# Kernel optimization log

Measured on AMD Instinct MI355X. Metric: run time of the kernel, lower is better.

## Reference

```python
"""One layer of a hybrid diffusion / flow-matching backbone over latent tokens, with the context as an un-noised prefix.

Inputs:  x (BATCH, SEQ, D_MODEL) noisy latent tokens (flattened GRID_W-wide grid),
         c (BATCH, D_MODEL) conditioning vector, ctx (BATCH, CTX_LEN, D_MODEL) context tokens,
         c_ctx (D_MODEL,) learned modulation vector for context tokens, plus per-layer weights.
Output:  (BATCH, SEQ, D_MODEL) final-RMSNormed latent stream.

Per layer: adaLN(c) -> RMSNorm -> one combined input projection -> parallel branches
[A: 2-D neighbourhood attention (learned 2-D relative position bias) over the latent grid plus all context keys;
 B: chunked spatial-gating MLP with a full 128x128 position-mixing matrix per channel group]
-> per-branch projection to D_MODEL -> per-channel sigmoid-gated sum -> output projection -> gated residual;
then adaLN -> RMSNorm -> PEER product-key single-neuron expert FFN -> gated residual. Final RMSNorm.
"""
import jax, jax.numpy as jnp
from jax import lax

D_MODEL = 1024
BATCH = 16
SEQ = 2048
DEPTH = 1

CTX_LEN = 256
GRID_W = 64
NA_HEADS = 8
HEAD_DIM = 64
NA_WIDTH = NA_HEADS * HEAD_DIM
NA_WIN_ROWS = 8
NA_WIN_COLS = 16
GM_GROUPS = 8
GM_CHUNK = 128
GM_WIDTH = D_MODEL // 2
GM_GROUP_DIM = GM_WIDTH // GM_GROUPS
PEER_HEADS = 8
PEER_N_KEYS = 128
PEER_EXPERTS = PEER_N_KEYS * PEER_N_KEYS
PEER_TOPK = 16
PEER_QDIM = 256
PEER_HALF = PEER_QDIM // 2
PEER_BLOCK = 128
ADA_CHUNKS = 6
EPS = 1e-6
NEG_INF = -1e30
IN_SPLITS = (NA_WIDTH, 2 * NA_WIDTH, 3 * NA_WIDTH, 3 * NA_WIDTH + GM_WIDTH,
             3 * NA_WIDTH + 2 * GM_WIDTH, 3 * NA_WIDTH + 2 * GM_WIDTH + D_MODEL)
IN_COLS = 3 * NA_WIDTH + 2 * GM_WIDTH + 2 * D_MODEL


def rmsnorm(x, g):
    xf = x.astype(jnp.float32)
    y = xf * lax.rsqrt(jnp.mean(xf * xf, axis=-1, keepdims=True) + EPS)
    return (y * g.astype(jnp.float32)).astype(x.dtype)


def layernorm(x, g):
    xf = x.astype(jnp.float32)
    xc = xf - jnp.mean(xf, axis=-1, keepdims=True)
    y = xc * lax.rsqrt(jnp.mean(xc * xc, axis=-1, keepdims=True) + EPS)
    return (y * g.astype(jnp.float32)).astype(x.dtype)


def modulate(h, shift, scale):
    return h * (1 + scale) + shift


def heads(z):
    return z.reshape(z.shape[:-1] + (NA_HEADS, HEAD_DIM))


def neighborhood_attention(q, k, v, k_ctx, v_ctx, rpb):
    """q,k,v: (B, S, H, Dh) latent; k_ctx, v_ctx: (B, C, H, Dh); rpb: (H, 2*NA_WIN_ROWS-1, 2*NA_WIN_COLS-1).
    Each latent query attends, in one softmax, to its clamped kh x NA_WIN_COLS grid window
    (with relative position bias) and to all context keys (no bias). Returns (B, S, NA_WIDTH)."""
    B, S = q.shape[0], q.shape[1]
    rows = S // GRID_W
    kh = min(NA_WIN_ROWS, rows)
    band = kh * GRID_W
    scale = HEAD_DIM ** -0.5
    qg = q.reshape(B, rows, GRID_W, NA_HEADS, HEAD_DIM)
    kg = k.reshape(B, rows, GRID_W, NA_HEADS, HEAD_DIM)
    vg = v.reshape(B, rows, GRID_W, NA_HEADS, HEAD_DIM)
    col = jnp.arange(GRID_W)
    col_start = jnp.clip(col - NA_WIN_COLS // 2, 0, GRID_W - NA_WIN_COLS)
    col_in = (col[None, :] >= col_start[:, None]) & (col[None, :] < col_start[:, None] + NA_WIN_COLS)
    band_mask = jnp.broadcast_to(col_in[:, None, :], (GRID_W, kh, GRID_W)).reshape(GRID_W, band)
    dc_idx = jnp.clip(col[None, :] - col[:, None] + NA_WIN_COLS - 1, 0, 2 * NA_WIN_COLS - 2)

    def row_step(r):
        rs = jnp.clip(r - NA_WIN_ROWS // 2, 0, rows - kh)
        q_r = lax.dynamic_index_in_dim(qg, r, axis=1, keepdims=False)
        k_b = lax.dynamic_slice_in_dim(kg, rs, kh, axis=1).reshape(B, band, NA_HEADS, HEAD_DIM)
        v_b = lax.dynamic_slice_in_dim(vg, rs, kh, axis=1).reshape(B, band, NA_HEADS, HEAD_DIM)
        dr_idx = rs + jnp.arange(kh) - r + NA_WIN_ROWS - 1
        bias = rpb[:, dr_idx][:, :, dc_idx]
        bias = bias.transpose(0, 2, 1, 3).reshape(NA_HEADS, GRID_W, band).astype(jnp.float32)
        s_loc = jnp.einsum('bqhd,bkhd->bhqk', q_r, k_b).astype(jnp.float32) * scale + bias
        s_loc = jnp.where(band_mask, s_loc, NEG_INF)
        s_ctx = jnp.einsum('bqhd,bchd->bhqc', q_r, k_ctx).astype(jnp.float32) * scale
        p = jax.nn.softmax(jnp.concatenate([s_loc, s_ctx], axis=-1), axis=-1).astype(v.dtype)
        return (jnp.einsum('bhqk,bkhd->bqhd', p[..., :band], v_b)
                + jnp.einsum('bhqc,bchd->bqhd', p[..., band:], v_ctx))

    o = lax.map(row_step, jnp.arange(rows))
    return jnp.moveaxis(o, 0, 1).reshape(B, S, NA_WIDTH)


def context_attention(q, k, v):
    """Context queries attend to all context keys (no position). (B, C, H, Dh) -> (B, C, NA_WIDTH)."""
    s = jnp.einsum('bqhd,bkhd->bhqk', q, k).astype(jnp.float32) * (HEAD_DIM ** -0.5)
    p = jax.nn.softmax(s, axis=-1).astype(v.dtype)
    o = jnp.einsum('bhqk,bkhd->bqhd', p, v)
    return o.reshape(o.shape[0], o.shape[1], NA_WIDTH)


def spatial_gating(gu, gv, ln_g, ws, bs):
    """gMLP spatial gating unit over chunks of GM_CHUNK positions: u * (W_s norm(v) + b),
    one full (bidirectional) W_s per channel group. gu, gv: (B, L, GM_WIDTH)."""
    B, L, _ = gv.shape
    n = L // GM_CHUNK
    u = jax.nn.gelu(gu)
    vn = layernorm(jax.nn.gelu(gv), ln_g)
    vg = vn.reshape(B, n, GM_CHUNK, GM_GROUPS, GM_GROUP_DIM)
    mixed = jnp.einsum('gpq,bnqgd->bnpgd', ws, vg) + bs.T[:, :, None]
    return u * mixed.reshape(B, L, GM_WIDTH)


def merge_branches(y_a, y_b, ga, gb, w_pa, w_pb, w_out):
    m = jax.nn.sigmoid(ga) * (y_a @ w_pa) + jax.nn.sigmoid(gb) * (y_b @ w_pb)
    return m @ w_out


def peer_ffn(h, wq, sub_keys, expert_u, expert_v):
    """PEER: per head, product-key retrieval of PEER_TOPK single-neuron experts out of PEER_N_KEYS^2;
    output = sum_heads sum_e g_e * gelu(u_e . x) * v_e. h: (B, L, D)."""
    B, L, D = h.shape
    blocks = h.reshape(B * L // PEER_BLOCK, PEER_BLOCK, D)

    def block(xb):
        q = (xb @ wq).reshape(PEER_BLOCK, PEER_HEADS, 2, PEER_HALF)
        s = jnp.einsum('thpd,hpkd->thpk', q, sub_keys).astype(jnp.float32)
        s_top, i_top = lax.top_k(s, PEER_TOPK)
        cand_s = (s_top[:, :, 0, :, None] + s_top[:, :, 1, None, :]).reshape(PEER_BLOCK, PEER_HEADS, PEER_TOPK * PEER_TOPK)
        cand_i = (i_top[:, :, 0, :, None] * PEER_N_KEYS + i_top[:, :, 1, None, :]).reshape(PEER_BLOCK, PEER_HEADS, PEER_TOPK * PEER_TOPK)
        best_s, best_pos = lax.top_k(cand_s, PEER_TOPK)
        experts = jnp.take_along_axis(cand_i, best_pos, axis=-1)
        g = jax.nn.softmax(best_s, axis=-1)
        act = jax.nn.gelu(jnp.einsum('thkd,td->thk', expert_u[experts], xb).astype(jnp.float32))
        wgt = (g * act).astype(xb.dtype)
        return jnp.einsum('thk,thkd->td', wgt, expert_v[experts])

    return lax.map(block, blocks).reshape(B, L, D)


def setup_inputs(seed: int = 0) -> dict:
    key = jax.random.key(seed)
    ks = jax.random.split(key, 21)
    nrm = jax.random.normal
    return {
        'x': nrm(ks[0], (BATCH, SEQ, D_MODEL), jnp.float32),
        'c': nrm(ks[1], (BATCH, D_MODEL), jnp.float32),
        'ctx': nrm(ks[2], (BATCH, CTX_LEN, D_MODEL), jnp.float32),
        'c_ctx': nrm(ks[3], (D_MODEL,), jnp.float32),
        'ada_w': nrm(ks[4], (DEPTH, D_MODEL, ADA_CHUNKS * D_MODEL), jnp.float32) * (0.3 * D_MODEL ** -0.5),
        'ada_b': nrm(ks[5], (DEPTH, ADA_CHUNKS * D_MODEL), jnp.float32) * 0.02,
        'norm1_g': 1.0 + 0.01 * nrm(ks[6], (DEPTH, D_MODEL), jnp.float32),
        'norm2_g': 1.0 + 0.01 * nrm(ks[7], (DEPTH, D_MODEL), jnp.float32),
        'w_in': nrm(ks[8], (DEPTH, D_MODEL, IN_COLS), jnp.float32) * D_MODEL ** -0.5,
        'na_rpb': nrm(ks[9], (DEPTH, NA_HEADS, 2 * NA_WIN_ROWS - 1, 2 * NA_WIN_COLS - 1), jnp.float32) * 0.1,
        'gm_ln_g': 1.0 + 0.01 * nrm(ks[10], (DEPTH, GM_WIDTH), jnp.float32),
        'gm_ws': nrm(ks[11], (DEPTH, GM_GROUPS, GM_CHUNK, GM_CHUNK), jnp.float32) * GM_CHUNK ** -0.5,
        'gm_bs': 1.0 + 0.02 * nrm(ks[12], (DEPTH, GM_GROUPS, GM_CHUNK), jnp.float32),
        'w_proj_a': nrm(ks[13], (DEPTH, NA_WIDTH, D_MODEL), jnp.float32) * NA_WIDTH ** -0.5,
        'w_proj_b': nrm(ks[14], (DEPTH, GM_WIDTH, D_MODEL), jnp.float32) * GM_WIDTH ** -0.5,
        'w_out': nrm(ks[15], (DEPTH, D_MODEL, D_MODEL), jnp.float32) * D_MODEL ** -0.5,
        'peer_wq': nrm(ks[16], (DEPTH, D_MODEL, PEER_HEADS * PEER_QDIM), jnp.float32) * D_MODEL ** -0.5,
        'peer_keys': nrm(ks[17], (DEPTH, PEER_HEADS, 2, PEER_N_KEYS, PEER_HALF), jnp.float32) * PEER_HALF ** -0.5,
        'peer_u': nrm(ks[18], (DEPTH, PEER_EXPERTS, D_MODEL), jnp.float32) * D_MODEL ** -0.5,
        'peer_v': nrm(ks[19], (DEPTH, PEER_EXPERTS, D_MODEL), jnp.float32) * 0.5,
        'final_g': 1.0 + 0.01 * nrm(ks[20], (D_MODEL,), jnp.float32),
    }


def reference(x, c, ctx, c_ctx, ada_w, ada_b, norm1_g, norm2_g, w_in, na_rpb, gm_ln_g, gm_ws, gm_bs,
              w_proj_a, w_proj_b, w_out, peer_wq, peer_keys, peer_u, peer_v, final_g):
    for layer in range(DEPTH):
        last = layer == DEPTH - 1
        sh1, sc1, g1, sh2, sc2, g2 = jnp.split(
            (jax.nn.silu(c) @ ada_w[layer] + ada_b[layer])[:, None, :], ADA_CHUNKS, axis=-1)
        csh1, csc1, cg1, csh2, csc2, cg2 = jnp.split(
            jax.nn.silu(c_ctx) @ ada_w[layer] + ada_b[layer], ADA_CHUNKS, axis=-1)
        w = w_in[layer]
        h = modulate(rmsnorm(x, norm1_g[layer]), sh1, sc1)
        hc = modulate(rmsnorm(ctx, norm1_g[layer]), csh1, csc1)
        q, k, v, gu, gv, ga, gb = jnp.split(h @ w, IN_SPLITS, axis=-1)
        if last:
            k_c, v_c = jnp.split(hc @ w[:, NA_WIDTH:3 * NA_WIDTH], 2, axis=-1)
        else:
            qc, k_c, v_c, guc, gvc, gac, gbc = jnp.split(hc @ w, IN_SPLITS, axis=-1)
        y_a = neighborhood_attention(heads(q), heads(k), heads(v), heads(k_c), heads(v_c), na_rpb[layer])
        y_b = spatial_gating(gu, gv, gm_ln_g[layer], gm_ws[layer], gm_bs[layer])
        x = x + g1 * merge_branches(y_a, y_b, ga, gb, w_proj_a[layer], w_proj_b[layer], w_out[layer])
        h2 = modulate(rmsnorm(x, norm2_g[layer]), sh2, sc2)
        x = x + g2 * peer_ffn(h2, peer_wq[layer], peer_keys[layer], peer_u[layer], peer_v[layer])
        if not last:
            yc_a = context_attention(heads(qc), heads(k_c), heads(v_c))
            yc_b = spatial_gating(guc, gvc, gm_ln_g[layer], gm_ws[layer], gm_bs[layer])
            ctx = ctx + cg1 * merge_branches(yc_a, yc_b, gac, gbc, w_proj_a[layer], w_proj_b[layer], w_out[layer])
            hc2 = modulate(rmsnorm(ctx, norm2_g[layer]), csh2, csc2)
            ctx = ctx + cg2 * peer_ffn(hc2, peer_wq[layer], peer_keys[layer], peer_u[layer], peer_v[layer])
    return rmsnorm(x, final_g)
```

## Files before the change

### kernel.hip

```cpp
#include <hip/hip_runtime.h>
#include <hip/hip_cooperative_groups.h>
#include <cstdio>
namespace cg = cooperative_groups;

#define LAS __attribute__((address_space(3)))
typedef _Float16 h16;
typedef _Float16 h16x2 __attribute__((ext_vector_type(2)));
typedef _Float16 h16x4 __attribute__((ext_vector_type(4)));
typedef _Float16 h16x8 __attribute__((ext_vector_type(8)));
typedef float f32x4 __attribute__((ext_vector_type(4)));
typedef float f32x2 __attribute__((ext_vector_type(2)));
typedef int i32x4 __attribute__((ext_vector_type(4)));
typedef int i32x2 __attribute__((ext_vector_type(2)));

constexpr int NTOK = 32768, DM = 1024, NCTXT = 4096, INC = 4608, SEQ = 2048, CTXL = 256;
constexpr int LDS_BYTES = 144 * 1024;
#ifndef REP_SEL
#define REP_SEL 1
#endif
#ifndef REP_GATH
#define REP_GATH 1
#endif
#ifndef REP_P3
#define REP_P3 1
#endif

constexpr size_t al256(size_t x) { return (x + 255) & ~(size_t)255; }
constexpr size_t OFF_WINT = 0;
constexpr size_t OFF_WPAT = OFF_WINT + (size_t)INC * DM * 2;
constexpr size_t OFF_WPBT = OFF_WPAT + (size_t)1024 * 512 * 2;
constexpr size_t OFF_WOUTT = OFF_WPBT + (size_t)1024 * 512 * 2;
constexpr size_t OFF_WQT = OFF_WOUTT + (size_t)1024 * 1024 * 2;
constexpr size_t OFF_BD = OFF_WQT + (size_t)2048 * 1024 * 2;
constexpr size_t OFF_U16 = OFF_BD + (size_t)2048 * 256 * 2;
constexpr size_t OFF_V16 = OFF_U16 + (size_t)16384 * 1024 * 2;
constexpr size_t OFF_WS16 = OFF_V16 + (size_t)16384 * 1024 * 2;
constexpr size_t OFF_MODP = OFF_WS16 + (size_t)8 * 128 * 128 * 2;
constexpr size_t OFF_MOD = OFF_MODP + (size_t)16 * 17 * 6144 * 4;
constexpr size_t OFF_R1 = al256(OFF_MOD + (size_t)17 * 6144 * 4);
constexpr size_t OFF_QB = OFF_R1 + (size_t)NTOK * DM * 2;
constexpr size_t OFF_KB = OFF_QB + (size_t)NTOK * 512 * 2;
constexpr size_t OFF_VT = OFF_KB + (size_t)NTOK * 512 * 2;
constexpr size_t OFF_GUV = OFF_VT + (size_t)NTOK * 512 * 2;
constexpr size_t OFF_GATES = OFF_GUV + (size_t)NTOK * 1024 * 2;
constexpr size_t OFF_MM = OFF_GATES + (size_t)NTOK * 2048 * 2;
constexpr size_t OFF_BAR = OFF_MM + (size_t)NTOK * DM * 2;
constexpr size_t WS_END = OFF_BAR + 256;
constexpr size_t OFF_U8 = OFF_U16;
constexpr size_t OFF_USC = OFF_V16;
constexpr size_t OFF_V8 = OFF_V16;
constexpr size_t OFF_VSC = OFF_V16 + (size_t)16384 * 1024;
constexpr size_t OFF_M1 = OFF_QB;
constexpr size_t OFF_SC16 = OFF_QB;
constexpr size_t OFF_Q16 = OFF_GATES;
constexpr size_t OFF_HC = OFF_MM;
constexpr size_t OFF_KC = OFF_HC + (size_t)NCTXT * DM * 2;
constexpr size_t OFF_VCT = OFF_KC + (size_t)NCTXT * 512 * 2;
static_assert(OFF_M1 + (size_t)NTOK * DM * 4 <= OFF_GATES, "m1 alias");
static_assert(WS_END <= (size_t)512 * 1024 * 1024, "workspace");

struct Params {
    const float* in[21];
    float* out;
    unsigned char* ws;
};
enum { I_X = 0, I_C, I_CTX, I_CCTX, I_ADAW, I_ADAB, I_N1G, I_N2G, I_WIN, I_RPB, I_LNG, I_GMWS, I_GMBS, I_WPA, I_WPB, I_WOUT, I_WQ, I_KEYS, I_PU, I_PV, I_FG };

__device__ __forceinline__ int launder(int x) { asm volatile("" : "+v"(x)); return x; }
__device__ __forceinline__ int fresh_tid() { int t = threadIdx.x; asm volatile("" : "+v"(t)); return t; }

__device__ __forceinline__ float sigmoidf_(float x) { return __builtin_amdgcn_rcpf(1.0f + __expf(-x)); }
__device__ __forceinline__ float gelu_tanh(float x) {
    const float t = 0.7978845608028654f * (x + 0.044715f * x * x * x);
    return x * __builtin_amdgcn_rcpf(1.0f + __expf(-2.0f * t));
}
__device__ __forceinline__ float silu_(float x) { return x * __builtin_amdgcn_rcpf(1.0f + __expf(-x)); }
__device__ __forceinline__ float wave_sum(float v) {
#pragma unroll
    for (int o = 32; o > 0; o >>= 1) v += __shfl_xor(v, o);
    return v;
}
__device__ __forceinline__ h16x8 pack8(f32x4 a, f32x4 b) {
    h16x8 o;
    o[0] = (h16)a[0]; o[1] = (h16)a[1]; o[2] = (h16)a[2]; o[3] = (h16)a[3];
    o[4] = (h16)b[0]; o[5] = (h16)b[1]; o[6] = (h16)b[2]; o[7] = (h16)b[3];
    return o;
}


__device__ __forceinline__ void grid_bar(unsigned* ctr, unsigned& epoch, unsigned nblk) {
    __syncthreads();
    epoch += 1u;
    if (threadIdx.x == 0) {
        __builtin_amdgcn_fence(__ATOMIC_RELEASE, "agent");
        asm volatile("s_waitcnt vmcnt(0)" ::: "memory");
        __hip_atomic_fetch_add(ctr, 1u, __ATOMIC_RELAXED, __HIP_MEMORY_SCOPE_AGENT);
        const unsigned target = epoch * nblk;
        unsigned spins = 0;
        while (__hip_atomic_load(ctr, __ATOMIC_RELAXED, __HIP_MEMORY_SCOPE_AGENT) < target) { __builtin_amdgcn_s_sleep(2); if (++spins > (1u << 24)) break; }
        __builtin_amdgcn_fence(__ATOMIC_ACQUIRE, "agent");
        asm volatile("s_waitcnt vmcnt(0)" ::: "memory");
    }
    __syncthreads();
}

namespace pg8 {
constexpr int BM = 256, BK = 64, HALF = 128, HTB = HALF * BK * 2, STAGE_BYTES = 8 * HTB, NXCD = 8, WGM = 8;
__device__ __forceinline__ int lds_byte(int r, int c) { const int st = (r >> 4) * 2 + (c >> 5), rr = r & 15, cc = c & 31, ob = rr * 64 + cc * 2; return st * 1024 + (ob ^ (((ob >> 9) & 1) << 5)); }
__device__ __forceinline__ void stage_rc(int b, int& R, int& C) { const int st = b / 1024, sb = b % 1024, swz = sb ^ (((sb >> 9) & 1) << 5); R = (st >> 1) * 16 + swz / 64; C = (st & 1) * 32 + (swz % 64) / 2; }
__device__ __forceinline__ int perm32(int rho) { const int n = rho >> 4, i = rho & 15; return 8 * (i >> 2) + 4 * n + (i & 3); }

struct Unit { int pm, pn; };
struct Gemm { const void* A; const void* Bt; int lda, ldb, M, N, K, a_pn_bytes; };

struct StaticOrder {
    int nM, nN, nwg, G, c;
    __device__ void init(int M, int N, int G_, int c_) { nM = M / BM; nN = N / BM; nwg = nM * nN; G = G_; c = c_; }
    __device__ bool next(int i, Unit& u) const {
        const long L = (long)i * G + c; if (L >= nwg) return false;
        int wgid = (int)L; { const int q = nwg / NXCD, r = nwg % NXCD, xcd = wgid % NXCD, off = wgid / NXCD; wgid = (xcd < r ? xcd * (q + 1) : r * (q + 1) + (xcd - r) * q) + off; }
        const int nig = WGM * nN, gid = wgid / nig, fm = gid * WGM, gsz = (nM - fm) < WGM ? (nM - fm) : WGM;
        u.pm = fm + ((wgid % nig) % gsz); u.pn = (wgid % nig) / gsz; return true;
    }
};

template <class Epi>
__device__ __forceinline__ void gemm_phase(LAS unsigned char* lds, const Gemm g, const StaticOrder& S, const Epi& E) {
    const int tid = fresh_tid(), wid = __builtin_amdgcn_readfirstlane(tid >> 6), lane = tid & 63, wr = wid >> 2, wc = wid & 3, fr = lane & 15, fq = lane >> 4;
    const int K = g.K, nt = K / BK;
    unsigned voffA[2], voffB[2];
#pragma unroll
    for (int i = 0; i < 2; ++i) { int R, C; stage_rc(tid * 16 + i * 8192, R, C); const int Rb = (R & ~31) + perm32(R & 31);
        voffA[i] = (unsigned)(R * g.lda + C) * 2u; voffB[i] = (unsigned)(Rb * g.ldb + C) * 2u; }
    const size_t kstep = (size_t)(BK * 2);
    const size_t hstepA = (size_t)HALF * g.lda * 2, hstepB = (size_t)HALF * g.ldb * 2;
    const size_t tstepA = 2 * hstepA, tstepB = 2 * hstepB;
    const unsigned ldsw = (unsigned)wid * 1024u;
    const int aoff = lds_byte(wr * 64 + fr, fq * 8), boff = lds_byte(wc * 32 + fr, fq * 8);
#define PG8_SA(b, h) (((b) * 2 + (h)) * HTB)
#define PG8_SB(b, h) ((4 + (b) * 2 + (h)) * HTB)
#define PG8_STAGE(bufoff, gbase, voff) do { _Pragma("unroll") for (int _i = 0; _i < 2; ++_i) \
        __builtin_amdgcn_global_load_lds((const unsigned*)((const char*)(gbase) + (voff)[_i]), (LAS unsigned*)(lds + (bufoff) + ldsw + _i * 8192), 16, 0, 0); } while (0)
#define PG8_LDA(dst, b, h) do { _Pragma("unroll") for (int m = 0; m < 4; ++m) _Pragma("unroll") for (int k = 0; k < 2; ++k) dst[m][k] = *(const LAS h16x8*)(lds + PG8_SA(b, h) + aoff + m * 2048 + k * 1024); } while (0)
#define PG8_LDB(dst, b, h) do { _Pragma("unroll") for (int n = 0; n < 2; ++n) _Pragma("unroll") for (int k = 0; k < 2; ++k) dst[n][k] = *(const LAS h16x8*)(lds + PG8_SB(b, h) + boff + n * 2048 + k * 1024); } while (0)
#define PG8_MMA(ai, bj, At, Bt) do { __builtin_amdgcn_s_setprio(1); _Pragma("unroll") for (int m = 0; m < 4; ++m) _Pragma("unroll") for (int n = 0; n < 2; ++n) _Pragma("unroll") for (int k = 0; k < 2; ++k) \
        acc[ai][bj][m][n] = __builtin_amdgcn_mfma_f32_16x16x32_f16(Bt[n][k], At[m][k], acc[ai][bj][m][n], 0, 0, 0); __builtin_amdgcn_s_setprio(0); } while (0)
#define PG8_WAIT_V(n) asm volatile("s_waitcnt vmcnt(" #n ")" ::: "memory")
#define PG8_WAIT_L(n) asm volatile("s_waitcnt lgkmcnt(" #n ")" ::: "memory")
#define PG8_BAR __builtin_amdgcn_s_barrier()
#define PG8_SCHED __builtin_amdgcn_sched_barrier(0)
    Unit cur, nxt; int ui = 0;
    if (!S.next(0, cur)) return;
    f32x4 acc[2][2][4][2];
#pragma unroll
    for (int a = 0; a < 2; ++a)
#pragma unroll
        for (int b = 0; b < 2; ++b)
#pragma unroll
            for (int m = 0; m < 4; ++m)
#pragma unroll
                for (int n = 0; n < 2; ++n) acc[a][b][m][n] = (f32x4){0.f, 0.f, 0.f, 0.f};
    h16x8 At[4][2], B0[2][2], B1[2][2];
    const char* cA = (const char*)g.A + (size_t)cur.pm * tstepA + (size_t)cur.pn * g.a_pn_bytes; const char* cB = (const char*)g.Bt + (size_t)cur.pn * tstepB;
    PG8_STAGE(PG8_SB(0, 0), cB, voffB); PG8_STAGE(PG8_SA(0, 0), cA, voffA); PG8_STAGE(PG8_SB(0, 1), cB + hstepB, voffB); PG8_STAGE(PG8_SA(0, 1), cA + hstepA, voffA);
    if (wr == 1) PG8_BAR;
    PG8_WAIT_V(4); PG8_BAR;
    PG8_STAGE(PG8_SB(1, 0), cB + kstep, voffB); PG8_STAGE(PG8_SA(1, 0), cA + kstep, voffA); PG8_STAGE(PG8_SB(1, 1), cB + hstepB + kstep, voffB);
    PG8_WAIT_V(6); PG8_BAR;
    for (;;) {
        const bool has_next = S.next(ui + 1, nxt);
        const char* nA = has_next ? (const char*)g.A + (size_t)nxt.pm * tstepA + (size_t)nxt.pn * g.a_pn_bytes : cA; const char* nB = has_next ? (const char*)g.Bt + (size_t)nxt.pn * tstepB : cB;
        for (int t = 0; t < nt; t += 2) {
            const bool last = (t == nt - 2);
            const char* a1 = cA + (size_t)(t + 1) * kstep;
            const char* a2 = last ? nA : cA + (size_t)(t + 2) * kstep; const char* b2 = last ? nB : cB + (size_t)(t + 2) * kstep;
            const char* a3 = a2 + kstep; const char* b3 = b2 + kstep;
            PG8_LDB(B0, 0, 0); PG8_SCHED; PG8_LDA(At, 0, 0); PG8_STAGE(PG8_SA(1, 1), a1 + hstepA, voffA);
            PG8_WAIT_L(8); PG8_BAR; PG8_WAIT_L(0); PG8_MMA(0, 0, At, B0); PG8_BAR; PG8_SCHED;
            PG8_LDB(B1, 0, 1); PG8_STAGE(PG8_SB(0, 0), b2, voffB);
            PG8_BAR; PG8_WAIT_L(0); PG8_MMA(0, 1, At, B1); PG8_BAR;
            PG8_LDA(At, 0, 1); PG8_STAGE(PG8_SA(0, 0), a2, voffA);
            PG8_BAR; PG8_WAIT_L(0); PG8_MMA(1, 0, At, B0); PG8_BAR; PG8_SCHED;
            PG8_STAGE(PG8_SB(0, 1), b2 + hstepB, voffB);
            PG8_WAIT_V(6); PG8_BAR; PG8_MMA(1, 1, At, B1); PG8_BAR;
            PG8_LDB(B0, 1, 0); PG8_SCHED; PG8_LDA(At, 1, 0); PG8_STAGE(PG8_SA(0, 1), a2 + hstepA, voffA);
            PG8_WAIT_L(8); PG8_BAR; PG8_WAIT_L(0); PG8_MMA(0, 0, At, B0); PG8_BAR; PG8_SCHED;
            PG8_LDB(B1, 1, 1); PG8_STAGE(PG8_SB(1, 0), b3, voffB);
            PG8_BAR; PG8_WAIT_L(0); PG8_MMA(0, 1, At, B1); PG8_BAR;
            PG8_LDA(At, 1, 1); PG8_STAGE(PG8_SA(1, 0), a3, voffA);
            PG8_BAR; PG8_WAIT_L(0); PG8_MMA(1, 0, At, B0); PG8_BAR; PG8_SCHED;
            PG8_STAGE(PG8_SB(1, 1), b3 + hstepB, voffB);
            PG8_WAIT_V(6); PG8_BAR; PG8_MMA(1, 1, At, B1); PG8_BAR;
        }
        E(acc, cur, wr, wc, fr, fq);
        if (!has_next) break;
#pragma unroll
        for (int a = 0; a < 2; ++a)
#pragma unroll
            for (int b = 0; b < 2; ++b)
#pragma unroll
                for (int m = 0; m < 4; ++m)
#pragma unroll
                    for (int n = 0; n < 2; ++n) acc[a][b][m][n] = (f32x4){0.f, 0.f, 0.f, 0.f};
        cur = nxt; cA = nA; cB = nB; ++ui;
    }
    PG8_WAIT_V(0);
    if (wr == 0) PG8_BAR;
    PG8_BAR;
#undef PG8_SA
#undef PG8_SB
#undef PG8_STAGE
#undef PG8_LDA
#undef PG8_LDB
#undef PG8_MMA
#undef PG8_WAIT_V
#undef PG8_WAIT_L
#undef PG8_BAR
#undef PG8_SCHED
}
}
typedef f32x4 AccT[2][2][4][2];

struct EpiIn {
    h16 *qb, *kb, *vt, *guv, *gates;
    __device__ __forceinline__ void operator()(const AccT& acc, const pg8::Unit& u, int wr, int wc, int fr, int fq) const {
        const int pn = u.pn;
        const int row0 = u.pm * 256 + wr * 64 + fr;
        const int cin = wc * 32 + 8 * fq;
        const int b = (u.pm * 256) >> 11, sb = ((u.pm * 256) & 2047) + wr * 64;
        if (pn < 2) {
            h16* base = qb + (size_t)row0 * 512 + pn * 256 + cin;
#pragma unroll
            for (int ai = 0; ai < 2; ++ai)
#pragma unroll
                for (int m = 0; m < 4; ++m)
#pragma unroll
                    for (int bj = 0; bj < 2; ++bj) *(h16x8*)(base + (ai * 128 + m * 16) * 512 + bj * 128) = pack8(acc[ai][bj][m][0], acc[ai][bj][m][1]);
        } else if (pn < 4) {
#pragma unroll
            for (int bj = 0; bj < 2; ++bj) {
                const int col = (pn & 1) * 256 + bj * 128 + cin, hd = col >> 6, d0 = col & 63;
                h16* base = kb + ((size_t)(b * 8 + hd) * 2048 + sb + fr) * 64 + d0;
#pragma unroll
                for (int ai = 0; ai < 2; ++ai)
#pragma unroll
                    for (int m = 0; m < 4; ++m) *(h16x8*)(base + (ai * 128 + m * 16) * 64) = pack8(acc[ai][bj][m][0], acc[ai][bj][m][1]);
            }
        } else if (pn < 6) {
#pragma unroll
            for (int bj = 0; bj < 2; ++bj) {
                const int cv = (pn - 4) * 256 + bj * 128 + cin, hd = cv >> 6, d0 = cv & 63;
                h16* base = vt + ((size_t)(b * 8 + hd) * 256 + (sb >> 3) + (fr >> 3)) * 512 + d0 * 8 + (fr & 7);
#pragma unroll
                for (int ai = 0; ai < 2; ++ai)
// ... 715 lines not shown
                    om = wave_or(om); am = wave_and(am);
                    om &= ~am;
                    while (om) {
                        const int bit = 31 - __builtin_clz(om);
                        om &= ~(1u << bit);
#pragma unroll
                        for (int q = 0; q < 4; ++q) {
                            const unsigned cand = T[q] | (1u << bit);
                            int cn = 0;
#pragma unroll
                            for (int m = 0; m < 4; ++m) cn += __popcll(__ballot((kk[q][m] & ~am) >= cand));
                            T[q] = (cn >= 16) ? cand : T[q];
                        }
                    }
#pragma unroll
                    for (int q = 0; q < 4; ++q) T[q] |= am;
#pragma unroll
                    for (int q = 0; q < 4; ++q) {
                        const int h = h0 + q;
                        int cnt_gt = 0;
#pragma unroll
                        for (int m = 0; m < 4; ++m) cnt_gt += __popcll(__ballot(kk[q][m] > T[q]));
                        const int need = 16 - cnt_gt;
                        int eq_before = 0, sel_before = 0;
#pragma unroll
                        for (int m = 0; m < 4; ++m) {
                            const unsigned long long em = __ballot(kk[q][m] == T[q]);
                            const int myeq = eq_before + __popcll(em & lm);
                            const bool sel = (kk[q][m] > T[q]) || (kk[q][m] == T[q] && myeq < need);
                            const unsigned long long sm = __ballot(sel);
                            const int pos = sel_before + __popcll(sm & lm);
                            if (sel) {
                                ex[h * 16 + pos] = i_top[(2 * h) * 16 + grp + 4 * m] * 128 + i_top[(2 * h + 1) * 16 + li];
                                sc[h * 16 + pos] = cv[q][m];
                            }
                            eq_before += __popcll(em); sel_before += __popcll(sm);
                        }
                    }
                }
                LDS_FENCE();
#pragma unroll
                for (int half = 0; half < 2; ++half) {
                    const int e = half * 64 + lane;
                    const float v = sc[e];
                    const float mx = row16_allmax(v);
                    const float pe = __expf(v - mx);
                    const float sm = row16_allsum(pe);
                    const float gate = pe * __builtin_amdgcn_rcpf(sm);
                    const int eid = ex[e];
                    const int pos = __hip_atomic_fetch_add(cnt + (eid >> 8), 1, __ATOMIC_RELAXED, __HIP_MEMORY_SCOPE_WORKGROUP);
                    uns_m[e] = eid | (pos << 14); uns_g[e] = gate;
                }
                LDS_FENCE();
                {
                    const int c = cnt[lane];
                    const int incl = wave_incl_scan(c);
                    base[lane] = incl - c;
                    LDS_FENCE();
#pragma unroll
                    for (int i = 0; i < 2; ++i) {
                        const int rm = uns_m[i * 64 + lane]; const float rg = uns_g[i * 64 + lane];
                        const int eid = rm & 16383, pos = rm >> 14;
                        const int dst = tt * 128 + base[eid >> 8] + pos;
                        se[dst] = (unsigned short)eid; sw[dst] = rg;
                    }
                    LDS_FENCE();
                }
            }
          }
          const int round = it5 - lead;
          if (round >= 0 && round < 4) {
            const size_t tok0 = (size_t)tg * 128 + wid * 16 + round * 4;
            LAS unsigned short* se = (LAS unsigned short*)(wl + 4608 + (round & 1) * 3072);
            LAS float* sw = (LAS float*)(wl + 4608 + (round & 1) * 3072 + 1024);
            const size_t tokg = tok0 + grp;
            const LAS unsigned short* me = se + grp * 128; LAS float* mw = sw + grp * 128;
            {
                const int li = launder(tid) & 15;
                h16x8 xr[2][4];
#pragma unroll
                for (int c = 0; c < 2; ++c)
#pragma unroll
                    for (int j = 0; j < 4; ++j) xr[c][j] = *(const h16x8*)(H2 + tokg * 1024 + c * 512 + li * 32 + 8 * j);
                float acc[64];
#pragma unroll
                for (int i = 0; i < 64; ++i) acc[i] = 0.f;
                i32x4 ru[2][2], rv[2][4]; float su[2], sv[2];
#define ELD(J, S_) do { const int e_ = me[(S_)]; const unsigned char* rp_ = U4 + (size_t)e_ * 1536 + li * 16; \
        ru[J][0] = *(const i32x4*)rp_; ru[J][1] = *(const i32x4*)(rp_ + 256); \
        _Pragma("unroll") for (int c = 0; c < 4; ++c) rv[J][c] = *(const i32x4*)(rp_ + 512 + c * 256); \
        { const f32x2 s2_ = *(const f32x2*)(USC + 2 * e_); su[J] = s2_.x; sv[J] = s2_.y; } } while (0)
#define ECP(J, S_) do { float d = 0.f; \
        _Pragma("unroll") for (int c = 0; c < 2; ++c) _Pragma("unroll") for (int k = 0; k < 4; ++k) { const h16x8 xv = xr[c][k]; const int w_ = ru[J][c][k]; \
            d = __builtin_amdgcn_fdot2(__builtin_amdgcn_cvt_scalef32_pk_f16_fp4(w_, 1.0f, 0), (h16x2){xv[0], xv[1]}, d, false); \
            d = __builtin_amdgcn_fdot2(__builtin_amdgcn_cvt_scalef32_pk_f16_fp4(w_, 1.0f, 1), (h16x2){xv[2], xv[3]}, d, false); \
            d = __builtin_amdgcn_fdot2(__builtin_amdgcn_cvt_scalef32_pk_f16_fp4(w_, 1.0f, 2), (h16x2){xv[4], xv[5]}, d, false); \
            d = __builtin_amdgcn_fdot2(__builtin_amdgcn_cvt_scalef32_pk_f16_fp4(w_, 1.0f, 3), (h16x2){xv[6], xv[7]}, d, false); } \
        d = row16_allsum(d); \
        const float wt_ = mw[(S_)] * gelu_tanh(d * su[J]) * sv[J]; \
        _Pragma("unroll") for (int c = 0; c < 4; ++c) _Pragma("unroll") for (int k = 0; k < 4; ++k) { \
            const f32x2 lo = __builtin_amdgcn_cvt_pk_f32_fp8(rv[J][c][k], false), hi = __builtin_amdgcn_cvt_pk_f32_fp8(rv[J][c][k], true); \
            acc[c * 16 + 4 * k] += wt_ * lo.x; acc[c * 16 + 4 * k + 1] += wt_ * lo.y; acc[c * 16 + 4 * k + 2] += wt_ * hi.x; acc[c * 16 + 4 * k + 3] += wt_ * hi.y; } } while (0)
                ELD(0, 0); ELD(1, 1);
#pragma unroll 1
                for (int s = 0; s < 128; s += 2) {
                    ECP(0, s);     if (s + 2 < 128) ELD(0, s + 2);
                    ECP(1, s + 1); if (s + 3 < 128) ELD(1, s + 3);
                }
#undef ELD
#undef ECP
                float* xo = p.out + tokg * 1024 + li * 16;
                const int b = (int)(tokg >> 11);
                const float* g2 = mod + (size_t)b * 6144 + 5 * 1024 + li * 16;
                const float* fg = p.in[I_FG] + li * 16;
                float ss = 0.f;
#pragma unroll
                for (int c = 0; c < 4; ++c) {
#pragma unroll
                    for (int q4 = 0; q4 < 4; ++q4) {
                        const f32x4 xv = *(const f32x4*)(xo + c * 256 + q4 * 4), gv = *(const f32x4*)(g2 + c * 256 + q4 * 4);
#pragma unroll
                        for (int j = 0; j < 4; ++j) { const float t = xv[j] + gv[j] * acc[c * 16 + q4 * 4 + j]; acc[c * 16 + q4 * 4 + j] = t; ss += t * t; }
                    }
                    asm volatile("" : "+v"(ss) :: "memory");
                }
                ss = row16_allsum(ss);
                const float r = rsqrtf(ss * (1.0f / 1024.0f) + 1e-6f);
#pragma unroll
                for (int c = 0; c < 4; ++c) {
#pragma unroll
                    for (int q4 = 0; q4 < 4; ++q4) {
                        const f32x4 fv = *(const f32x4*)(fg + c * 256 + q4 * 4);
                        f32x4 ov;
#pragma unroll
                        for (int j = 0; j < 4; ++j) ov[j] = acc[c * 16 + q4 * 4 + j] * r * fv[j];
                        *(f32x4*)(xo + c * 256 + q4 * 4) = ov;
                    }
                    asm volatile("" ::: "memory");
                }
            }
            LDS_FENCE();
          }
        }
    }
}

__global__ void __launch_bounds__(512, 2) mega(Params p) {
    extern __shared__ __attribute__((aligned(16))) unsigned char shm[];
    LAS unsigned char* lds = (LAS unsigned char*)shm;
    cg::grid_group grid = cg::this_grid();
    unsigned char* ws = p.ws;
    const int G = (int)gridDim.x, c = (int)blockIdx.x;
    unsigned* bar = (unsigned*)(ws + OFF_BAR); unsigned epoch = 0;

    if (p.ws == nullptr) grid.sync();
    phase0(p, (float*)shm);
    grid_bar(bar, epoch, (unsigned)G);
    phase1(p, (float*)shm);
    grid_bar(bar, epoch, (unsigned)G);
    {
        pg8::StaticOrder S; S.init(NTOK, INC, G, c);
        pg8::Gemm g{ws + OFF_R1, ws + OFF_WINT, 1024, 1024, NTOK, INC, 1024, 0};
        EpiIn E{(h16*)(ws + OFF_QB), (h16*)(ws + OFF_KB), (h16*)(ws + OFF_VT), (h16*)(ws + OFF_GUV), (h16*)(ws + OFF_GATES)};
        pg8::gemm_phase(lds, g, S, E);
        pg8::StaticOrder S2; S2.init(NCTXT, 1024, G, c);
        pg8::Gemm g2{ws + OFF_HC, ws + OFF_WINT + (size_t)512 * 1024 * 2, 1024, 1024, NCTXT, 1024, 1024, 0};
        EpiCtx E2{(h16*)(ws + OFF_KC), (h16*)(ws + OFF_VCT)};
        pg8::gemm_phase(lds, g2, S2, E2);
    }
    grid_bar(bar, epoch, (unsigned)G);
    {
        for (int rep3 = 0; rep3 < REP_P3; ++rep3) {
        for (int u = c; u < 512; u += G) attn_unit(p, u);
        for (int n = c; n < 256; n += G) sgu_unit(p, n, lds);
        }
    }
    grid_bar(bar, epoch, (unsigned)G);
    {
        pg8::StaticOrder S; S.init(NTOK, 1024, G, c);
        pg8::Gemm ga{ws + OFF_R1, ws + OFF_WPAT, 1024, 512, NTOK, 1024, 512, 0};
        EpiM1 E1{(h16*)(ws + OFF_M1), (const h16*)(ws + OFF_GATES)};
        pg8::gemm_phase(lds, ga, S, E1);
        pg8::Gemm gb{ws + OFF_R1 + 1024, ws + OFF_WPBT, 1024, 512, NTOK, 1024, 512, 0};
        EpiM2 E2{(const h16*)(ws + OFF_M1), (const h16*)(ws + OFF_GATES), (h16*)(ws + OFF_MM)};
        pg8::gemm_phase(lds, gb, S, E2);
    }
    grid_bar(bar, epoch, (unsigned)G);
    {
        pg8::StaticOrder S; S.init(NTOK, 1024, G, c);
        pg8::Gemm g{ws + OFF_MM, ws + OFF_WOUTT, 1024, 1024, NTOK, 1024, 1024, 0};
        EpiX1 E{p.in[I_X], (const float*)(ws + OFF_MOD), p.out};
        pg8::gemm_phase(lds, g, S, E);
    }
    grid_bar(bar, epoch, (unsigned)G);
    phase6(p, (float*)shm);
    grid_bar(bar, epoch, (unsigned)G);
    {
        pg8::StaticOrder S; S.init(NTOK, 2048, G, c);
        pg8::Gemm g{ws + OFF_R1, ws + OFF_WQT, 1024, 1024, NTOK, 2048, 1024, 0};
        EpiH16 E{(h16*)(ws + OFF_SC16), 2048};
        pg8::gemm_phase(lds, g, S, E);
    }
    grid_bar(bar, epoch, (unsigned)G);
    peer_phase(p, lds, bar, epoch);
}

extern "C" void kernel_launch(void* const* d_in, const int* in_sizes, int n_in, void* d_out, int out_size, void* d_ws, size_t ws_size, hipStream_t stream) {
    static int grid_blocks = 0;
    if (!grid_blocks) {
        int dev = 0, cus = 0, per_cu = 0;
        hipGetDevice(&dev);
        hipDeviceGetAttribute(&cus, hipDeviceAttributeMultiprocessorCount, dev);
        hipFuncSetAttribute((const void*)mega, hipFuncAttributeMaxDynamicSharedMemorySize, LDS_BYTES);
        hipOccupancyMaxActiveBlocksPerMultiprocessor(&per_cu, (const void*)mega, 512, LDS_BYTES);
        if (per_cu < 1) per_cu = 1;
        grid_blocks = cus * per_cu;
        if (ws_size < WS_END) fprintf(stderr, "kernel_launch: workspace too small: %zu < %zu\n", ws_size, (size_t)WS_END);
    }
    hipMemsetAsync((unsigned char*)d_ws + OFF_BAR, 0, 256, stream);
    Params p{};
    for (int i = 0; i < 21; ++i) p.in[i] = (const float*)d_in[i];
    p.out = (float*)d_out; p.ws = (unsigned char*)d_ws;
    void* args[] = {&p};
    hipError_t e = hipLaunchCooperativeKernel((const void*)mega, dim3(grid_blocks), dim3(512), args, LDS_BYTES, stream);
    if (e != hipSuccess) fprintf(stderr, "cooperative launch failed: %s (grid %d)\n", hipGetErrorString(e), grid_blocks);
}
```

Before: 2.247 ms.

## Replace flat grid barrier with hierarchical per-XCD two-level barrier

```diff
diff --git a/kernel.hip b/kernel.hip
--- a/kernel.hip
+++ b/kernel.hip
@@ -45,7 +45,7 @@
 constexpr size_t OFF_GATES = OFF_GUV + (size_t)NTOK * 1024 * 2;
 constexpr size_t OFF_MM = OFF_GATES + (size_t)NTOK * 2048 * 2;
 constexpr size_t OFF_BAR = OFF_MM + (size_t)NTOK * DM * 2;
-constexpr size_t WS_END = OFF_BAR + 256;
+constexpr size_t WS_END = OFF_BAR + 16384;
 constexpr size_t OFF_U8 = OFF_U16;
 constexpr size_t OFF_USC = OFF_V16;
 constexpr size_t OFF_V8 = OFF_V16;
@@ -100,6 +100,68 @@
         while (__hip_atomic_load(ctr, __ATOMIC_RELAXED, __HIP_MEMORY_SCOPE_AGENT) < target) { __builtin_amdgcn_s_sleep(2); if (++spins > (1u << 24)) break; }
         __builtin_amdgcn_fence(__ATOMIC_ACQUIRE, "agent");
         asm volatile("s_waitcnt vmcnt(0)" ::: "memory");
+    }
+    __syncthreads();
+}
+
+
+#define XB_TMO      128
+#define XB_XCNT(j)  (256  + 64 * (j))
+#define XB_XSUB(j)  (1280 + 64 * (j))
+#define XB_XGEN(j)  (2304 + 64 * (j))
+#define XB_TOP      3328
+#define XB_TOPGEN   3392
+#define XCD_BAR_WORDS 3456
+#define XB_SPIN_CAP (1u << 20)
+__device__ __forceinline__ unsigned xb_ld(unsigned* p)              { return __hip_atomic_load(p, __ATOMIC_RELAXED, __HIP_MEMORY_SCOPE_AGENT); }
+__device__ __forceinline__ unsigned xb_add(unsigned* p, unsigned v) { return __hip_atomic_fetch_add(p, v, __ATOMIC_RELAXED, __HIP_MEMORY_SCOPE_AGENT); }
+__device__ __forceinline__ unsigned xb_xcc_id() { return (unsigned)__builtin_amdgcn_s_getreg((3 << 11) | 20) & 0xFu; }
+#define XB_SPIN(cond, bar) do { unsigned _sp = 0; while (cond) { __builtin_amdgcn_s_sleep(1); \
+    if ((++_sp & 255u) == 0u) { if (xb_ld(&(bar)[XB_TMO])) break; if (_sp > XB_SPIN_CAP) { atomicAdd(&(bar)[XB_TMO], 1u); break; } } } } while (0)
+struct XcdBarrier { unsigned* bar; unsigned x; volatile LAS unsigned* st; };
+__device__ __forceinline__ XcdBarrier xcd_barrier_post(unsigned* bar, volatile LAS unsigned* st) {
+    XcdBarrier b; b.bar = bar; b.x = xb_xcc_id(); b.st = st;
+    if (threadIdx.x == 0) (void)xb_add(&bar[XB_XCNT(b.x)], 1u);
+    return b;
+}
+__device__ __forceinline__ void xcd_barrier_complete(unsigned* bar, unsigned x, unsigned& nloc, unsigned& nx) {
+    const unsigned G = gridDim.x * gridDim.y * gridDim.z;
+    unsigned sum, cnt, mine, sp = 0u;
+    for (;;) {
+        sum = 0u; cnt = 0u; mine = 0u;
+#pragma unroll
+        for (unsigned j = 0; j < 16; ++j) { const unsigned c = xb_ld(&bar[XB_XCNT(j)]); sum += c; cnt += (c > 0u) ? 1u : 0u; mine = (j == x) ? c : mine; }
+        if (sum == G) break;
+        __builtin_amdgcn_s_sleep(1);
+        if ((++sp & 255u) == 0u) { if (xb_ld(&bar[XB_TMO])) break; if (sp > XB_SPIN_CAP) { atomicAdd(&bar[XB_TMO], 1u); break; } }
+    }
+    nloc = mine > 0u ? mine : 1u; nx = cnt > 0u ? cnt : 1u;
+}
+__device__ __forceinline__ void xcd_barrier(const XcdBarrier& b) {
+    asm volatile("s_waitcnt vmcnt(0)" ::: "memory");
+    __syncthreads();
+    if (threadIdx.x == 0) {
+        unsigned* bar = b.bar;
+        __builtin_amdgcn_s_waitcnt(0);
+        unsigned nloc = b.st[0], nx = b.st[1];
+        if (nloc == 0u) { xcd_barrier_complete(bar, b.x, nloc, nx); b.st[0] = nloc; b.st[1] = nx; }
+        const unsigned old = xb_add(&bar[XB_XSUB(b.x)], 1u);
+        const unsigned gen = old / nloc;
+        if (old + 1u == (gen + 1u) * nloc) {
+            __builtin_amdgcn_fence(__ATOMIC_RELEASE, "agent");
+            asm volatile("s_waitcnt vmcnt(0)" ::: "memory");
+            const unsigned og = xb_add(&bar[XB_TOP], 1u);
+            const unsigned tg = og / nx;
+            if (og + 1u == (tg + 1u) * nx) xb_add(&bar[XB_TOPGEN], 1u);
+            else XB_SPIN(xb_ld(&bar[XB_TOPGEN]) == tg, bar);
+            __builtin_amdgcn_fence(__ATOMIC_ACQUIRE, "agent");
+            xb_add(&bar[XB_XGEN(b.x)], 1u);
+            asm volatile("s_waitcnt vmcnt(0)" ::: "memory");
+        } else {
+            XB_SPIN(xb_ld(&bar[XB_XGEN(b.x)]) == gen, bar);
+            __builtin_amdgcn_fence(__ATOMIC_ACQUIRE, "agent");
+            asm volatile("s_waitcnt vmcnt(0)" ::: "memory");
+        }
     }
     __syncthreads();
 }
@@ -1121,12 +1183,16 @@
     unsigned char* ws = p.ws;
     const int G = (int)gridDim.x, c = (int)blockIdx.x;
     unsigned* bar = (unsigned*)(ws + OFF_BAR); unsigned epoch = 0;
+    volatile LAS unsigned* xst = (volatile LAS unsigned*)(lds + (LDS_BYTES - 16));
+    if (threadIdx.x < 2) xst[threadIdx.x] = 0u;
+    __syncthreads();
+    const XcdBarrier xb = xcd_barrier_post(bar, xst);
 
     if (p.ws == nullptr) grid.sync();
     phase0(p, (float*)shm);
-    grid_bar(bar, epoch, (unsigned)G);
+    xcd_barrier(xb);
     phase1(p, (float*)shm);
-    grid_bar(bar, epoch, (unsigned)G);
+    xcd_barrier(xb);
     {
         pg8::StaticOrder S; S.init(NTOK, INC, G, c);
         pg8::Gemm g{ws + OFF_R1, ws + OFF_WINT, 1024, 1024, NTOK, INC, 1024, 0};
@@ -1137,14 +1203,14 @@
         EpiCtx E2{(h16*)(ws + OFF_KC), (h16*)(ws + OFF_VCT)};
         pg8::gemm_phase(lds, g2, S2, E2);
     }
-    grid_bar(bar, epoch, (unsigned)G);
+    xcd_barrier(xb);
     {
         for (int rep3 = 0; rep3 < REP_P3; ++rep3) {
         for (int u = c; u < 512; u += G) attn_unit(p, u);
         for (int n = c; n < 256; n += G) sgu_unit(p, n, lds);
         }
     }
-    grid_bar(bar, epoch, (unsigned)G);
+    xcd_barrier(xb);
     {
         pg8::StaticOrder S; S.init(NTOK, 1024, G, c);
         pg8::Gemm ga{ws + OFF_R1, ws + OFF_WPAT, 1024, 512, NTOK, 1024, 512, 0};
@@ -1154,23 +1220,23 @@
         EpiM2 E2{(const h16*)(ws + OFF_M1), (const h16*)(ws + OFF_GATES), (h16*)(ws + OFF_MM)};
         pg8::gemm_phase(lds, gb, S, E2);
     }
-    grid_bar(bar, epoch, (unsigned)G);
+    xcd_barrier(xb);
     {
         pg8::StaticOrder S; S.init(NTOK, 1024, G, c);
         pg8::Gemm g{ws + OFF_MM, ws + OFF_WOUTT, 1024, 1024, NTOK, 1024, 1024, 0};
         EpiX1 E{p.in[I_X], (const float*)(ws + OFF_MOD), p.out};
         pg8::gemm_phase(lds, g, S, E);
     }
-    grid_bar(bar, epoch, (unsigned)G);
+    xcd_barrier(xb);
     phase6(p, (float*)shm);
-    grid_bar(bar, epoch, (unsigned)G);
+    xcd_barrier(xb);
     {
         pg8::StaticOrder S; S.init(NTOK, 2048, G, c);
         pg8::Gemm g{ws + OFF_R1, ws + OFF_WQT, 1024, 1024, NTOK, 2048, 1024, 0};
         EpiH16 E{(h16*)(ws + OFF_SC16), 2048};
         pg8::gemm_phase(lds, g, S, E);
     }
-    grid_bar(bar, epoch, (unsigned)G);
+    xcd_barrier(xb);
     peer_phase(p, lds, bar, epoch);
 }
 
@@ -1186,7 +1252,7 @@
         grid_blocks = cus * per_cu;
         if (ws_size < WS_END) fprintf(stderr, "kernel_launch: workspace too small: %zu < %zu\n", ws_size, (size_t)WS_END);
     }
-    hipMemsetAsync((unsigned char*)d_ws + OFF_BAR, 0, 256, stream);
+    hipMemsetAsync((unsigned char*)d_ws + OFF_BAR, 0, 16384, stream);
     Params p{};
     for (int i = 0; i < 21; ++i) p.in[i] = (const float*)d_in[i];
     p.out = (float*)d_out; p.ws = (unsigned char*)d_ws;
```

New measurement: 2.093 ms. 1.07x faster.
